# Kernel tuning notes

Hardware: AMD Instinct MI355X
Metric: run time of the kernel (lower is better)

The kernel has to match this reference:

```python
"""Hybrid streaming-encoder trunk: interleaved forgetting-attention / RG-LRU layers, each
wrapped in a Conformer-style macaron pair of half-step SwiGLU FFNs, pre-RMSNorm, one final RMSNorm.

Layer i uses token mixer (i mod 2): 0 -> forgetting attention (FoX), 1 -> Griffin RG-LRU block.
Inputs:  x (BATCH, SEQ, D_MODEL) float32 plus stacked per-layer / per-mixer parameters.
Output:  (BATCH, SEQ, D_MODEL).
"""
import jax, jax.numpy as jnp
from jax import lax

D_MODEL = 1024
BATCH = 2
SEQ = 8192
DEPTH = 2

N_MIXERS = 2
N_A = (DEPTH + 1) // 2
N_B = DEPTH // 2
FOX_HEADS = 16
FOX_HEAD_DIM = D_MODEL // FOX_HEADS
Q_BLOCK = 128
RNN_WIDTH = (4 * D_MODEL // 3) // 128 * 128
RNN_BLOCKS = 16
RNN_BLOCK_W = RNN_WIDTH // RNN_BLOCKS
CONV_WIDTH = 4
RG_C = 8.0
D_FF = (8 * D_MODEL // 3 + 255) // 256 * 256
RMS_EPS = 1e-6


def rmsnorm(x, g):
    xf = x.astype(jnp.float32)
    y = xf * lax.rsqrt(jnp.mean(xf * xf, axis=-1, keepdims=True) + RMS_EPS)
    return (y * g.astype(jnp.float32)).astype(x.dtype)


def swiglu(h, w_gu, w_down):
    g, u = jnp.split(h @ w_gu, 2, axis=-1)
    return (jax.nn.silu(g) * u) @ w_down


def forgetting_attention_mixer(h, w_in, b_f, w_out):
    """FoX: softmax attention with logit[t,s] += sum_{s<j<=t} log f_j, causal per frame, no RoPE."""
    B, T, _ = h.shape
    proj = h @ w_in
    q, k, v, f_logit = jnp.split(proj, [D_MODEL, 2 * D_MODEL, 3 * D_MODEL], axis=-1)
    q = q.reshape(B, T, FOX_HEADS, FOX_HEAD_DIM)
    k = k.reshape(B, T, FOX_HEADS, FOX_HEAD_DIM)
    v = v.reshape(B, T, FOX_HEADS, FOX_HEAD_DIM)
    log_f = jax.nn.log_sigmoid(f_logit.astype(jnp.float32) + b_f.astype(jnp.float32))
    F = jnp.transpose(jnp.cumsum(log_f, axis=1), (0, 2, 1))
    scale = FOX_HEAD_DIM ** -0.5
    k_pos = jnp.arange(T)

    def q_block(i):
        start = i * Q_BLOCK
        qb = lax.dynamic_slice_in_dim(q, start, Q_BLOCK, axis=1)
        Fq = lax.dynamic_slice_in_dim(F, start, Q_BLOCK, axis=2)
        s = jnp.einsum('bqhd,bkhd->bhqk', qb, k, preferred_element_type=jnp.float32) * scale
        s = s + Fq[..., :, None] - F[..., None, :]
        q_pos = start + jnp.arange(Q_BLOCK)
        s = jnp.where(k_pos[None, :] <= q_pos[:, None], s, -jnp.inf)
        p = jax.nn.softmax(s, axis=-1)
        return jnp.einsum('bhqk,bkhd->bqhd', p.astype(v.dtype), v)

    out = lax.map(q_block, jnp.arange(T // Q_BLOCK))
    out = jnp.moveaxis(out, 0, 1).reshape(B, T, D_MODEL)
    return out @ w_out


def _lru_combine(c1, c2):
    a1, b1 = c1
    a2, b2 = c2
    return a1 * a2, a2 * b1 + b2


def rglru_mixer(h, w_in, conv_w, conv_b, w_a, b_a, w_i, b_i, lam, w_out):
    """Griffin recurrent block: GeLU gate branch * (causal conv4 -> RG-LRU) branch."""
    B, T, _ = h.shape
    gate_br, rec_br = jnp.split(h @ w_in, 2, axis=-1)
    gate_br = jax.nn.gelu(gate_br)
    xp = jnp.pad(rec_br, ((0, 0), (CONV_WIDTH - 1, 0), (0, 0)))
    xc = conv_b + xp[:, 0:T] * conv_w[0]
    for j in range(1, CONV_WIDTH):
        xc = xc + xp[:, j:j + T] * conv_w[j]
    xb = xc.reshape(B, T, RNN_BLOCKS, RNN_BLOCK_W)
    r = jax.nn.sigmoid((jnp.einsum('btnc,ncd->btnd', xb, w_a).reshape(B, T, RNN_WIDTH) + b_a).astype(jnp.float32))
    gi = jax.nn.sigmoid((jnp.einsum('btnc,ncd->btnd', xb, w_i).reshape(B, T, RNN_WIDTH) + b_i).astype(jnp.float32))
    log_a = -RG_C * r * jax.nn.softplus(-lam.astype(jnp.float32))
    a = jnp.exp(log_a)
    b = jnp.sqrt(-jnp.expm1(2.0 * log_a)) * (gi * xc.astype(jnp.float32))
    _, hs = lax.associative_scan(_lru_combine, (a, b), axis=1)
    y = hs.astype(h.dtype) * gate_br
    return y @ w_out


def _normal(key, shape, fan_in):
    return jax.random.normal(key, shape, jnp.float32) * (fan_in ** -0.5)


def _gain(key, shape):
    return 1.0 + 0.05 * jax.random.normal(key, shape, jnp.float32)


def setup_inputs(seed: int = 0) -> dict:
    key = jax.random.key(seed)
    ks = jax.random.split(key, 24)
    D, R = D_MODEL, RNN_WIDTH
    a0 = jax.random.uniform(ks[20], (N_B, R), jnp.float32, 0.9, 0.999)
    s0 = a0 ** (1.0 / RG_C)
    return {
        "x": jax.random.normal(ks[0], (BATCH, SEQ, D), jnp.float32),
        "ffn1_norm": _gain(ks[1], (DEPTH, D)),
        "ffn1_w_gu": _normal(ks[2], (DEPTH, D, 2 * D_FF), D),
        "ffn1_w_down": _normal(ks[3], (DEPTH, D_FF, D), D_FF),
        "mix_norm": _gain(ks[4], (DEPTH, D)),
        "ffn2_norm": _gain(ks[5], (DEPTH, D)),
        "ffn2_w_gu": _normal(ks[6], (DEPTH, D, 2 * D_FF), D),
        "ffn2_w_down": _normal(ks[7], (DEPTH, D_FF, D), D_FF),
        "fox_w_in": _normal(ks[8], (N_A, D, 3 * D + FOX_HEADS), D),
        "fox_b_f": 2.0 + 0.5 * jax.random.normal(ks[9], (N_A, FOX_HEADS), jnp.float32),
        "fox_w_out": _normal(ks[10], (N_A, D, D), D),
        "lru_w_in": _normal(ks[11], (N_B, D, 2 * R), D),
        "lru_conv_w": _normal(ks[12], (N_B, CONV_WIDTH, R), CONV_WIDTH),
        "lru_conv_b": 0.02 * jax.random.normal(ks[13], (N_B, R), jnp.float32),
        "lru_w_a": _normal(ks[14], (N_B, RNN_BLOCKS, RNN_BLOCK_W, RNN_BLOCK_W), RNN_BLOCK_W),
        "lru_b_a": 0.02 * jax.random.normal(ks[15], (N_B, R), jnp.float32),
        "lru_w_i": _normal(ks[16], (N_B, RNN_BLOCKS, RNN_BLOCK_W, RNN_BLOCK_W), RNN_BLOCK_W),
        "lru_b_i": 0.02 * jax.random.normal(ks[17], (N_B, R), jnp.float32),
        "lru_lambda": jnp.log(s0) - jnp.log1p(-s0),
        "lru_w_out": _normal(ks[18], (N_B, R, D), R),
        "final_norm": _gain(ks[19], (D,)),
    }


def reference(x, ffn1_norm, ffn1_w_gu, ffn1_w_down, mix_norm, ffn2_norm, ffn2_w_gu, ffn2_w_down,
              fox_w_in, fox_b_f, fox_w_out, lru_w_in, lru_conv_w, lru_conv_b, lru_w_a, lru_b_a,
              lru_w_i, lru_b_i, lru_lambda, lru_w_out, final_norm):
    for i in range(DEPTH):
        x = x + 0.5 * swiglu(rmsnorm(x, ffn1_norm[i]), ffn1_w_gu[i], ffn1_w_down[i])
        h = rmsnorm(x, mix_norm[i])
        j = i // N_MIXERS
        if i % N_MIXERS == 0:
            m = forgetting_attention_mixer(h, fox_w_in[j], fox_b_f[j], fox_w_out[j])
        else:
            m = rglru_mixer(h, lru_w_in[j], lru_conv_w[j], lru_conv_b[j], lru_w_a[j], lru_b_a[j],
                            lru_w_i[j], lru_b_i[j], lru_lambda[j], lru_w_out[j])
        x = x + m
        x = x + 0.5 * swiglu(rmsnorm(x, ffn2_norm[i]), ffn2_w_gu[i], ffn2_w_down[i])
    return rmsnorm(x, final_norm)
```

## Files before the change

### kernel.hip

```cpp
#define DUP_PH -1
#define DUP_SYNC 0
#include <hip/hip_runtime.h>
#include <hip/hip_cooperative_groups.h>
#include <cstdio>
#include <cstdint>
namespace cg = cooperative_groups;
__device__ __forceinline__ int otid() { int t = (int)threadIdx.x; asm volatile("" : "+v"(t)); return t; }
__device__ __forceinline__ int osgpr(int v) { asm volatile("" : "+s"(v)); return v; }
namespace pg8 {
#define PG8_LAS __attribute__((address_space(3)))
typedef unsigned short bf16_t;
typedef short bf16x8 __attribute__((ext_vector_type(8)));
typedef float f32x4 __attribute__((ext_vector_type(4)));
typedef unsigned u32x4 __attribute__((ext_vector_type(4)));
constexpr int BM = 256, BK = 64, HALF = 128, HTB = HALF * BK * 2  , STAGE_BYTES = 8 * HTB, NXCD = 8, WGM = 8;

__host__ __device__ __forceinline__ int lds_byte(int r, int c) { const int st = (r >> 4) * 2 + (c >> 5), rr = r & 15, cc = c & 31, ob = rr * 64 + cc * 2; return st * 1024 + (ob ^ (((ob >> 9) & 1) << 5)); }
__host__ __device__ __forceinline__ void stage_rc(int b, int& R, int& C) { const int st = b / 1024, sb = b % 1024, swz = sb ^ (((sb >> 9) & 1) << 5); R = (st >> 1) * 16 + swz / 64; C = (st & 1) * 32 + (swz % 64) / 2; }
__host__ __device__ __forceinline__ int perm32(int rho) { const int n = rho >> 4, i = rho & 15; return 8 * (i >> 2) + 4 * n + (i & 3); }

struct Unit { int pm, pn; };
struct Gemm { const bf16_t* A; const bf16_t* Bt; int M, N, K; };

struct StaticOrder {
// ... 41 lines not shown
                for (int bj = 0; bj < 2; ++bj) { f32x4 v0 = acc[ai][bj][m][0] + bv[bj][0], v1 = acc[ai][bj][m][1] + bv[bj][1];
                    if (ACT == 1) { f32x2 a = gelu_pk((f32x2){v0[0], v0[1]}), b = gelu_pk((f32x2){v0[2], v0[3]}), c = gelu_pk((f32x2){v1[0], v1[1]}), d = gelu_pk((f32x2){v1[2], v1[3]});
                        v0 = (f32x4){a.x, a.y, b.x, b.y}; v1 = (f32x4){c.x, c.y, d.x, d.y}; }
                    v0 = v0 * sc; v1 = v1 * sc; u32x4 w; w.x = cvt_pk_bf16(v0[0], v0[1]); w.y = cvt_pk_bf16(v0[2], v0[3]); w.z = cvt_pk_bf16(v1[0], v1[1]); w.w = cvt_pk_bf16(v1[2], v1[3]);
                    *(u32x4*)(rowp + bj * HALF) = w; } }
    }
};

typedef unsigned u32x2 __attribute__((ext_vector_type(2)));
__device__ __forceinline__ float rstd_row(const float* ss, int row) {
    const float s = __hip_atomic_load(ss + row, __ATOMIC_RELAXED, __HIP_MEMORY_SCOPE_AGENT);
    return 1.0f / sqrtf(s * (1.0f / 1024.0f) + 1e-6f);
}
__device__ __forceinline__ float fast_sigmoid(float v) { return __builtin_amdgcn_rcpf(1.0f + __builtin_amdgcn_exp2f(-1.4426950408889634f * v)); }
struct EpiSwiGLU {
    static constexpr bool PERM = true, AFTER_DRAIN = false;
    bf16_t* H; const float* ss;
    __device__ __forceinline__ void operator()(const f32x4 (&acc)[2][2][4][2], const Unit& u, int wr, int wc, int fr, int fq) const {
        const int hc0 = u.pn * 128 + wc * 32 + 8 * fq;
#pragma unroll
        for (int ai = 0; ai < 2; ++ai)
#pragma unroll
            for (int m = 0; m < 4; ++m) { const int row = u.pm * BM + ai * HALF + wr * 64 + m * 16 + fr; const float rs = rstd_row(ss, row);
                float hv[8];
#pragma unroll
                for (int n = 0; n < 2; ++n)
#pragma unroll
                    for (int e = 0; e < 4; ++e) { const float g = acc[ai][0][m][n][e] * rs, uu = acc[ai][1][m][n][e] * rs; hv[4 * n + e] = g * fast_sigmoid(g) * uu; }
                u32x4 w; w.x = cvt_pk_bf16(hv[0], hv[1]); w.y = cvt_pk_bf16(hv[2], hv[3]); w.z = cvt_pk_bf16(hv[4], hv[5]); w.w = cvt_pk_bf16(hv[6], hv[7]);
                *(u32x4*)(H + (size_t)row * 2816 + hc0) = w; }
    }
};
struct EpiResid {
    static constexpr bool PERM = false, AFTER_DRAIN = false;
    const float* xin; float* xout; bf16_t* xb; float* ss; float alpha;
    __device__ __forceinline__ void operator()(const f32x4 (&acc)[2][2][4][2], const Unit& u, int wr, int wc, int fr, int fq) const {
        const int col0 = u.pn * BM + wc * 32 + 4 * fq;
#pragma unroll
        for (int ai = 0; ai < 2; ++ai)
#pragma unroll
            for (int m = 0; m < 4; ++m) { const int row = u.pm * BM + ai * HALF + wr * 64 + m * 16 + fr; const size_t off = (size_t)row * 1024 + col0; float s = 0.f;
#pragma unroll
                for (int bj = 0; bj < 2; ++bj)
#pragma unroll
                    for (int n = 0; n < 2; ++n) { const f32x4 xi = *(const f32x4*)(xin + off + bj * HALF + n * 16); const f32x4 o = xi + acc[ai][bj][m][n] * alpha;
                        *(f32x4*)(xout + off + bj * HALF + n * 16) = o; s += (o[0] * o[0] + o[1] * o[1]) + (o[2] * o[2] + o[3] * o[3]);
                        u32x2 w; w.x = cvt_pk_bf16(o[0], o[1]); w.y = cvt_pk_bf16(o[2], o[3]); *(u32x2*)(xb + off + bj * HALF + n * 16) = w; }
                s += __shfl_xor(s, 16); s += __shfl_xor(s, 32);
                if (fq == 0) __hip_atomic_fetch_add(ss + row, s, __ATOMIC_RELAXED, __HIP_MEMORY_SCOPE_AGENT); }
    }
};
struct EpiQKV {
    static constexpr bool PERM = true, AFTER_DRAIN = false;
    bf16_t* Q; size_t split_stride; const float* ss; float scale0; float* nrm;
    __device__ __forceinline__ void operator()(const f32x4 (&acc)[2][2][4][2], const Unit& u, int wr, int wc, int fr, int fq) const {
        int colt = u.pn * BM; const int t = colt >> 10; bf16_t* base = Q + (size_t)t * split_stride; colt -= t << 10; const float sc = (t == 0) ? scale0 : 1.f;
        const int col0 = colt + wc * 32 + 8 * fq; float mx[2][2] = {{0.f, 0.f}, {0.f, 0.f}};
#pragma unroll
        for (int ai = 0; ai < 2; ++ai)
#pragma unroll
            for (int m = 0; m < 4; ++m) { const int row = u.pm * BM + ai * HALF + wr * 64 + m * 16 + fr; const float rs = rstd_row(ss, row) * sc; bf16_t* rowp = base + (size_t)row * 1024 + col0;
#pragma unroll
                for (int bj = 0; bj < 2; ++bj) { const f32x4 v0 = acc[ai][bj][m][0] * rs, v1 = acc[ai][bj][m][1] * rs;
                    { float q = (v0[0] * v0[0] + v0[1] * v0[1]) + (v0[2] * v0[2] + v0[3] * v0[3]) + (v1[0] * v1[0] + v1[1] * v1[1]) + (v1[2] * v1[2] + v1[3] * v1[3]);
                      q += __shfl_xor(q, 16); q += __shfl_xor(q, 32); mx[ai][bj] = fmaxf(mx[ai][bj], q); }
                    u32x4 w; w.x = cvt_pk_bf16(v0[0], v0[1]); w.y = cvt_pk_bf16(v0[2], v0[3]); w.z = cvt_pk_bf16(v1[0], v1[1]); w.w = cvt_pk_bf16(v1[2], v1[3]);
                    *(u32x4*)(rowp + bj * HALF) = w; } }
        if (t < 2) {
#pragma unroll
            for (int ai = 0; ai < 2; ++ai)
#pragma unroll
                for (int bj = 0; bj < 2; ++bj) { float q = mx[ai][bj]; q = fmaxf(q, __shfl_xor(q, 1)); q = fmaxf(q, __shfl_xor(q, 2)); q = fmaxf(q, __shfl_xor(q, 4)); q = fmaxf(q, __shfl_xor(q, 8));
                    const int head = (colt + bj * HALF + wc * 32) >> 6, rt = (u.pm * BM + ai * HALF + wr * 64) >> 6;
                    if (fr == 0 && fq == 0) nrm[(((size_t)t * 16 + head) * 256 + rt) * 2 + (wc & 1)] = q; } }
    }
};
__device__ __forceinline__ float gelu_tanh(float v) { const float u2 = 1.5957691216057308f * (v + 0.044715f * v * v * v); return v * fast_sigmoid(u2); }
struct EpiLruIn {
    static constexpr bool PERM = true, AFTER_DRAIN = false;
    bf16_t* GATE; bf16_t* REC; const float* ss;
// ... 472 lines not shown
        }
    }
    __syncthreads();
}

constexpr size_t WS_BAR = 7 * MiB, BAR_BYTES = 16384;
constexpr int MISC_OFF = 131072 + 320;
struct Args { const float* in[21]; float* out; unsigned char* ws; int ph_lo, ph_hi; };
enum { I_X = 0, I_F1N, I_F1GU, I_F1D, I_MIXN, I_F2N, I_F2GU, I_F2D, I_FOXIN, I_FOXBF, I_FOXOUT, I_LIN, I_LCW, I_LCB, I_LWA, I_LBA, I_LWI, I_LBI, I_LLAM, I_LOUT, I_FINN };

template <bool GU> __device__ __forceinline__ void tr_item(const float* W, int ldw, int K, int nblk, const float* gain, bf16* WT, LAS float* scr, int item, int lane) {
    const int kb = item / nblk, nb = item - kb * nblk, k0 = 64 * kb, n0 = 32 * nb;
#pragma unroll 8
    for (int i = 0; i < 32; ++i) { const int kk = 2 * i + (lane >> 5); float w = W[(size_t)(k0 + kk) * ldw + n0 + (lane & 31)]; if (gain) w *= gain[k0 + kk]; scr[kk * 33 + (lane & 31)] = w; }
    asm volatile("s_waitcnt lgkmcnt(0)" ::: "memory");
    int row0 = n0;
    if (GU) { const int c = (n0 < FF) ? n0 : n0 - FF; row0 = 256 * (c >> 7) + (c & 127) + ((n0 < FF) ? 0 : 128); }
    const int c8 = lane & 7;
#pragma unroll
    for (int j = 0; j < 4; ++j) { const int n = (lane >> 3) + 8 * j; const LAS float* s = scr + (8 * c8) * 33 + n;
        v4u o; o.x = pk2(s[0 * 33], s[1 * 33]); o.y = pk2(s[2 * 33], s[3 * 33]); o.z = pk2(s[4 * 33], s[5 * 33]); o.w = pk2(s[6 * 33], s[7 * 33]);
        *(v4u*)(WT + (size_t)(row0 + n) * K + k0 + 8 * c8) = o; }
    asm volatile("s_waitcnt lgkmcnt(0)" ::: "memory");
}

template <class Epi> __device__ __forceinline__ void run_gemm(LAS unsigned char* lds, const bf16* A, const bf16* Bt, int N, int K, const Epi& E) {
    pg8::Gemm g{A, Bt, M, N, K}; pg8::StaticOrder S; S.init(M, N, osgpr((int)gridDim.x), osgpr((int)blockIdx.x));
    pg8::gemm_phase<Epi, pg8::StaticOrder, PG8_ALIGN, PG8_SP2>(lds, g, S, E);
}

__device__ __forceinline__ float expm1_small(float x) {
    float p = 1.0f / 5040.0f; p = p * x + 1.0f / 720.0f; p = p * x + 1.0f / 120.0f; p = p * x + 1.0f / 24.0f; p = p * x + 1.0f / 6.0f; p = p * x + 0.5f; p = p * x + 1.0f; return p * x;
}
template <bool PASSB> __device__ __forceinline__ void lru_phase(LAS unsigned char* L, const Args& args, int vcu, int G, int tid, bf16* YOUT) {
    const int lane = tid & 63, wave = __builtin_amdgcn_readfirstlane(tid >> 6), fr = lane & 15, fq = lane >> 4;
    LAS bf16* Wt = (LAS bf16*)(L);
    LAS bf16* xcb = (LAS bf16*)(L + 33280);
    LAS float* xcf = (LAS float*)(L + 46592);
    LAS float* Aa = (LAS float*)(L + 67072);
    LAS float* Bb = (LAS float*)(L + 87552);
    LAS bf16* recs = (LAS bf16*)(L + 108032);
    LAS float* sub = (LAS float*)(L + 118752);
    LAS float* carry = (LAS float*)(L + 121312);
    LAS float* cst = (LAS float*)(L + 121632);
    unsigned char* ws = args.ws;
    const bf16* Wg = (const bf16*)(ws + WS_WLG); const float* sp = (const float*)(ws + WS_SP);
    const bf16* GATE = (const bf16*)(ws + WS_BIG); const bf16* REC = (const bf16*)(ws + WS_BIG + 40 * MiB);
    f32x2* SUM = (f32x2*)(ws + WS_LSUM);
    const int n = vcu & 15, ustep = G >> 4, u0 = vcu >> 4;
    unsigned zero = 0u; asm volatile("" : "+v"(zero));
    const int rr0 = tid / 10, pc0 = tid - rr0 * 10, rr1 = (tid + 512) / 10, pc1 = (tid + 512) - rr1 * 10;
#define LRU_REC_LOAD(uu, q0_, q1_) do { const int b_ = (uu) >> 7, t0_ = ((uu) & 127) * 64; q0_ = (v4u){zero, zero, zero, zero}; q1_ = q0_; \
        if (t0_ - 3 + rr0 >= 0) q0_ = *(const v4u*)(REC + ((size_t)b_ * T + t0_ - 3 + rr0) * R + n * 80 + pc0 * 8); \
        if (tid + 512 < 670) q1_ = *(const v4u*)(REC + ((size_t)b_ * T + t0_ - 3 + rr1) * R + n * 80 + pc1 * 8); } while (0)
#define LRU_SUM_LOAD(uu, sq_) do { const int b_ = (uu) >> 7, j_ = (uu) & 127, lo_ = (j_ < ustep) ? 0 : j_ - ustep; const f32x2* S_ = SUM + ((size_t)b_ * 128) * R + n * 80 + tid; \
        _Pragma("unroll") for (int i_ = 0; i_ < 16; ++i_) { sq_[i_] = (f32x2){1.f, 0.f}; if (tid < 80 && lo_ + i_ < j_) sq_[i_] = S_[(size_t)(lo_ + i_) * R]; } } while (0)
    v4u rq0, rq1; f32x2 sq[16];
    LRU_REC_LOAD(u0, rq0, rq1);
    if (PASSB) LRU_SUM_LOAD(u0, sq);
    for (int p = tid; p < 1920; p += 512) { const int row = p / 12, pc = p - row * 12; *(LAS v4u*)(Wt + row * 104 + pc * 8) = *(const v4u*)(Wg + (size_t)(n * 160 + row) * 96 + pc * 8); }
    if (tid < 128) { const int row = tid >> 1, pc = tid & 1; *(LAS v4u*)(xcb + row * 104 + 80 + pc * 8) = (v4u){zero, zero, zero, zero}; }
    if (tid < 80) { const int c = n * 80 + tid;
        cst[0 * 80 + tid] = args.in[I_LCW][0 * R + c]; cst[1 * 80 + tid] = args.in[I_LCW][1 * R + c]; cst[2 * 80 + tid] = args.in[I_LCW][2 * R + c]; cst[3 * 80 + tid] = args.in[I_LCW][3 * R + c];
        cst[4 * 80 + tid] = args.in[I_LCB][c]; cst[5 * 80 + tid] = args.in[I_LBA][c]; cst[6 * 80 + tid] = args.in[I_LBI][c]; cst[7 * 80 + tid] = sp[c]; }
    float hc = 0.f;
    for (int u = u0; u < 256; u += ustep) {
        const int b = u >> 7, j = u & 127, t0 = j * 64; const size_t rowg0 = (size_t)b * T + t0;
        *(LAS v4u*)(recs + rr0 * 80 + pc0 * 8) = rq0; if (tid + 512 < 670) *(LAS v4u*)(recs + rr1 * 80 + pc1 * 8) = rq1;
        if (PASSB && tid < 80) { if (j < ustep) hc = 0.f;
#pragma unroll
            for (int i = 0; i < 16; ++i) hc = sq[i].x * hc + sq[i].y;
            carry[tid] = hc; }
        v4u gq0 = (v4u){zero, zero, zero, zero}, gq1 = gq0;
        if (PASSB) { gq0 = *(const v4u*)(GATE + (rowg0 + rr0) * R + n * 80 + pc0 * 8); if (tid + 512 < 640) gq1 = *(const v4u*)(GATE + (rowg0 + rr1) * R + n * 80 + pc1 * 8); }
        if (u + ustep < 256) { LRU_REC_LOAD(u + ustep, rq0, rq1); if (PASSB) LRU_SUM_LOAD(u + ustep, sq); }
        __syncthreads();
#pragma unroll
        for (int i = 0; i < 10; ++i) { const int idx = tid + 512 * i, t = idx / 80, c = idx - t * 80;
            float x = cst[4 * 80 + c];
#pragma unroll
            for (int jj = 0; jj < 4; ++jj) x += cst[jj * 80 + c] * bf2f(recs[(t + jj) * 80 + c]);
            xcf[t * 80 + c] = x; xcb[t * 104 + c] = (bf16)f2bf(x); }
        __syncthreads();
        { const int mt = wave & 3, ct0 = (wave >> 2) ? 3 : 0, ct1 = (wave >> 2) ? 5 : 3, tok = 16 * mt + fr;
            for (int ct = ct0; ct < ct1; ++ct) { f32x4 ga = (f32x4){0.f, 0.f, 0.f, 0.f}, gi = ga;
#pragma unroll
                for (int kk = 0; kk < 3; ++kk) { const bf16x8 xf = *(const LAS bf16x8*)(xcb + tok * 104 + 32 * kk + 8 * fq);
                    const bf16x8 wa = *(const LAS bf16x8*)(Wt + (16 * ct + fr) * 104 + 32 * kk + 8 * fq), wi = *(const LAS bf16x8*)(Wt + (80 + 16 * ct + fr) * 104 + 32 * kk + 8 * fq);
                    ga = __builtin_amdgcn_mfma_f32_16x16x32_bf16(wa, xf, ga, 0, 0, 0); gi = __builtin_amdgcn_mfma_f32_16x16x32_bf16(wi, xf, gi, 0, 0, 0); }
                const int ch0 = 16 * ct + 4 * fq; const f32x4 xv = *(const LAS f32x4*)(xcf + tok * 80 + ch0);
                const f32x4 bav = *(const LAS f32x4*)(cst + 5 * 80 + ch0), biv = *(const LAS f32x4*)(cst + 6 * 80 + ch0), spv = *(const LAS f32x4*)(cst + 7 * 80 + ch0); f32x4 av, bv;
#pragma unroll
                for (int e = 0; e < 4; ++e) {
                    const float r = pg8::fast_sigmoid(ga[e] + bav[e]), ig = pg8::fast_sigmoid(gi[e] + biv[e]);
                    const float la = -8.0f * r * spv[e]; float a, om;
                    if (la > -0.125f) { a = 1.0f + expm1_small(la); om = -expm1_small(2.0f * la); } else { a = expf(la); om = -expm1f(2.0f * la); }
                    av[e] = a; bv[e] = __builtin_amdgcn_sqrtf(om) * (ig * xv[e]); }
                *(LAS f32x4*)(Aa + tok * 80 + ch0) = av; *(LAS f32x4*)(Bb + tok * 80 + ch0) = bv; } }
        __syncthreads();
        const int ch = tid % 80, s = tid / 80;
        if (tid < 320) { float Ap = 1.f, Bp = 0.f;
#pragma unroll
            for (int tt = 0; tt < 16; ++tt) { const int t = 16 * s + tt; const float a = Aa[t * 80 + ch], bb = Bb[t * 80 + ch]; Ap *= a; Bp = a * Bp + bb; }
            sub[(s * 80 + ch) * 2] = Ap; sub[(s * 80 + ch) * 2 + 1] = Bp; }
        __syncthreads();
        if (!PASSB) {
            if (tid < 80) { float Ap = 1.f, Bp = 0.f;
#pragma unroll
                for (int s2 = 0; s2 < 4; ++s2) { const float a = sub[(s2 * 80 + tid) * 2], bb = sub[(s2 * 80 + tid) * 2 + 1]; Ap *= a; Bp = a * Bp + bb; }
                SUM[((size_t)b * 128 + j) * R + n * 80 + tid] = (f32x2){Ap, Bp}; }
        } else {
            if (tid < 320) { float h = carry[ch];
                for (int s2 = 0; s2 < s; ++s2) h = sub[(s2 * 80 + ch) * 2] * h + sub[(s2 * 80 + ch) * 2 + 1];
#pragma unroll
                for (int tt = 0; tt < 16; ++tt) { const int t = 16 * s + tt; h = Aa[t * 80 + ch] * h + Bb[t * 80 + ch]; Bb[t * 80 + ch] = h; } }
            __syncthreads();
#define LRU_OUT(rr_, pc_, gv) do { const f32x4 h0 = *(const LAS f32x4*)(Bb + (rr_) * 80 + (pc_) * 8), h1 = *(const LAS f32x4*)(Bb + (rr_) * 80 + (pc_) * 8 + 4); v4u o; \
                o.x = pk2(h0[0] * bf2f((unsigned short)(gv.x & 0xffffu)), h0[1] * bf2f((unsigned short)(gv.x >> 16))); o.y = pk2(h0[2] * bf2f((unsigned short)(gv.y & 0xffffu)), h0[3] * bf2f((unsigned short)(gv.y >> 16))); \
                o.z = pk2(h1[0] * bf2f((unsigned short)(gv.z & 0xffffu)), h1[1] * bf2f((unsigned short)(gv.z >> 16))); o.w = pk2(h1[2] * bf2f((unsigned short)(gv.w & 0xffffu)), h1[3] * bf2f((unsigned short)(gv.w >> 16))); \
                *(v4u*)(YOUT + (rowg0 + (rr_)) * R + n * 80 + (pc_) * 8) = o; } while (0)
            LRU_OUT(rr0, pc0, gq0); if (tid + 512 < 640) LRU_OUT(rr1, pc1, gq1);
#undef LRU_OUT
        }
        __syncthreads();
    }
#undef LRU_REC_LOAD
#undef LRU_SUM_LOAD
}

__device__ __forceinline__ void p0_prologue(LAS unsigned char* lds, const Args& args, int vcu, int G, int tid) {
    const int lane = tid & 63, wave = __builtin_amdgcn_readfirstlane(tid >> 6);
    unsigned char* ws = args.ws;
    LAS float* scr = (LAS float*)(lds + wave * 16384);
    const int gw = vcu * NWAVES + wave, NGW = G * NWAVES;
    constexpr int I_GU = (D / 64) * (NGU / 32), I_DN = (FF / 64) * (D / 32), I_QKV = (D / 64) * (NQKV / 32), I_WO = (D / 64) * (D / 32), I_LI = (D / 64) * (2 * R / 32), I_LO = (R / 64) * (D / 32);
    constexpr int NITEMS = 4 * I_GU + 4 * I_DN + I_QKV + I_WO + I_LI + I_LO;
#define TR_DECODE(it_, W_, gn_, WT_, ldw_, K_, nblk_, gu_, r_) do { int q_ = (it_); gu_ = 0; gn_ = nullptr; \
        if (q_ < 4 * I_GU) { const int f = q_ / I_GU; q_ -= f * I_GU; const int layer = f >> 1; \
            W_ = ((f & 1) ? args.in[I_F2GU] : args.in[I_F1GU]) + (size_t)layer * D * NGU; gn_ = ((f & 1) ? args.in[I_F2N] : args.in[I_F1N]) + layer * D; \
            WT_ = (bf16*)(ws + WS_WGU + f * WGU_BYTES); ldw_ = NGU; K_ = D; nblk_ = NGU / 32; gu_ = 1; } \
        else if ((q_ -= 4 * I_GU) < 4 * I_DN) { const int f = q_ / I_DN; q_ -= f * I_DN; const int layer = f >> 1; \
            W_ = ((f & 1) ? args.in[I_F2D] : args.in[I_F1D]) + (size_t)layer * FF * D; WT_ = (bf16*)(ws + WS_WD + f * WD_BYTES); ldw_ = D; K_ = FF; nblk_ = D / 32; } \
        else if ((q_ -= 4 * I_DN) < I_QKV) { W_ = args.in[I_FOXIN]; gn_ = args.in[I_MIXN]; WT_ = (bf16*)(ws + WS_WQKV); ldw_ = NFOX; K_ = D; nblk_ = NQKV / 32; } \
        else if ((q_ -= I_QKV) < I_WO) { W_ = args.in[I_FOXOUT]; WT_ = (bf16*)(ws + WS_WO); ldw_ = D; K_ = D; nblk_ = D / 32; } \
        else if ((q_ -= I_WO) < I_LI) { W_ = args.in[I_LIN]; gn_ = args.in[I_MIXN] + D; WT_ = (bf16*)(ws + WS_WLIN); ldw_ = 2 * R; K_ = D; nblk_ = 2 * R / 32; } \
        else { q_ -= I_LI; W_ = args.in[I_LOUT]; WT_ = (bf16*)(ws + WS_WLOUT); ldw_ = D; K_ = R; nblk_ = D / 32; } \
        r_ = q_; } while (0)
#define TR_LOAD(v_, W_, ldw_, nblk_, r_) do { const int kb_ = (r_) / (nblk_), nb_ = (r_) - kb_ * (nblk_); const float* p_ = (W_) + (size_t)(64 * kb_ + (lane >> 3)) * (ldw_) + 32 * nb_ + 4 * (lane & 7); \
        _Pragma("unroll") for (int i_ = 0; i_ < 8; ++i_) v_[i_] = *(const f32x4*)(p_ + (size_t)(8 * i_) * (ldw_)); } while (0)
    {
        const float* W = nullptr; const float* gn = nullptr; bf16* WT = nullptr; int ldw = 0, K = 0, nblk = 1, gu = 0, r = 0; f32x4 cur[8];
        int it = gw;
        if (it < NITEMS) { TR_DECODE(it, W, gn, WT, ldw, K, nblk, gu, r); TR_LOAD(cur, W, ldw, nblk, r); }
        while (it < NITEMS) {
            const int itn = it + NGW; const float* Wn = nullptr; const float* gnn = nullptr; bf16* WTn = nullptr; int ldwn = 0, Kn = 0, nblkn = 1, gun = 0, rn = 0; f32x4 nxt[8];
            if (itn < NITEMS) { TR_DECODE(itn, Wn, gnn, WTn, ldwn, Kn, nblkn, gun, rn); TR_LOAD(nxt, Wn, ldwn, nblkn, rn); }
            const int kb = r / nblk, nb = r - kb * nblk, k0 = 64 * kb, n0 = 32 * nb;
#pragma unroll
            for (int i = 0; i < 8; ++i) { const int kk = 8 * i + (lane >> 3); const float g = gn ? gn[k0 + kk] : 1.0f; LAS float* sp_ = scr + kk * 33 + 4 * (lane & 7);
                sp_[0] = cur[i][0] * g; sp_[1] = cur[i][1] * g; sp_[2] = cur[i][2] * g; sp_[3] = cur[i][3] * g; }
// ... 83 lines not shown
    if (threadIdx.x < 16) ((LAS unsigned*)(lds + MISC_OFF))[threadIdx.x] = 0u;
    __syncthreads();
    XcdBarrier xbar = xcd_barrier_post((unsigned*)(args.ws + WS_BAR), (volatile LAS unsigned*)(lds + MISC_OFF));
    unsigned char* ws = args.ws;
    float* ssb = (float*)(ws + WS_SS); bf16* XB = (bf16*)(ws + WS_XB);
    bf16* HB = (bf16*)(ws + WS_BIG); bf16* QB_ = (bf16*)(ws + WS_BIG); bf16* KB = (bf16*)(ws + WS_BIG + 32 * MiB); bf16* VB = (bf16*)(ws + WS_BIG + 64 * MiB);
    bf16* GATE = (bf16*)(ws + WS_BIG); bf16* REC = (bf16*)(ws + WS_BIG + 40 * MiB);
    for (int pp = args.ph_lo; pp < args.ph_hi; ++pp) {
        int ph = pp; bool dummy = false;
        if (DUP_PH >= 0) { dummy = (pp == DUP_PH); ph = (pp <= DUP_PH) ? pp : pp - 1; }
        const int tid = otid(), G = osgpr((int)gridDim.x), bx = osgpr((int)blockIdx.x);
        const int vcu = (G % 8 == 0) ? (bx % 8) * (G / 8) + bx / 8 : bx;
        int kind = 0, f = 0, ssi = 0; const bf16* A = XB; const bf16* Bt = nullptr; int K = D; const float* xin = args.out; float alpha = 1.f;
        switch (ph) {
            case 0: kind = 0; break;
            case 1: kind = 1; f = 0; ssi = 0; break;
            case 2: kind = 2; A = HB; Bt = (const bf16*)(ws + WS_WD + 0 * WD_BYTES); K = FF; xin = args.in[I_X]; alpha = 0.5f; ssi = 1; break;
            case 3: kind = 3; break;
            case 4: kind = 4; break;
            case 5: kind = 2; A = QB_; Bt = (const bf16*)(ws + WS_WO); K = D; alpha = 1.f; ssi = 2; break;
            case 6: kind = 1; f = 1; ssi = 2; break;
            case 7: kind = 2; A = HB; Bt = (const bf16*)(ws + WS_WD + 1 * WD_BYTES); K = FF; alpha = 0.5f; ssi = 3; break;
            case 8: kind = 1; f = 2; ssi = 3; break;
            case 9: kind = 2; A = HB; Bt = (const bf16*)(ws + WS_WD + 2 * WD_BYTES); K = FF; alpha = 0.5f; ssi = 4; break;
            case 10: kind = 5; break;
            case 11: kind = 6; break;
            case 12: kind = 7; break;
            case 13: kind = 2; A = GATE; Bt = (const bf16*)(ws + WS_WLOUT); K = R; alpha = 1.f; ssi = 5; break;
            case 14: kind = 1; f = 3; ssi = 5; break;
            case 15: kind = 2; A = HB; Bt = (const bf16*)(ws + WS_WD + 3 * WD_BYTES); K = FF; alpha = 0.5f; ssi = 6; break;
            default: kind = 8; break;
        }
        if (dummy) { alpha = 0.f; if (kind == 2) ssi = 7; }
        bf16* const OB = dummy ? (bf16*)(ws + 218 * MiB) : QB_; bf16* const YB = dummy ? (bf16*)(ws + WS_BIG + 80 * MiB) : GATE;
        if (KON(0) && kind == 0) { p0_prologue(lds, args, vcu, G, tid); }
        else if (KON(1) && kind == 1) { pg8::EpiSwiGLU E{HB, ssb + (size_t)ssi * M}; run_gemm(lds, XB, (const bf16*)(ws + WS_WGU + f * WGU_BYTES), NGU, D, E); }
        else if (KON(2) && kind == 2) { pg8::EpiResid E{xin, args.out, XB, ssb + (size_t)ssi * M, alpha}; run_gemm(lds, A, Bt, D, K, E); }
        else if (KON(3) && kind == 3) { pg8::EpiQKV E{QB_, (size_t)M * D, ssb + 1 * M, attn_body::C2, (float*)(ws + WS_NRM)}; run_gemm(lds, XB, (const bf16*)(ws + WS_WQKV), NQKV, D, E); flogit_phase(args, vcu, G, tid); }
        else if (KON(4) && kind == 4) {
            LAS float* Gl = (LAS float*)(lds + 86016); LAS float* wsum = (LAS float*)(lds + 86016 + 32768); LAS unsigned* tsw = (LAS unsigned*)(lds + 86016 + 32768 + 64);
            for (int item = vcu; item < 256; item += G) { const int bh = item >> 3, s = item & 7;
                attn_cumsum((const float*)(ws + WS_LOGF) + (size_t)bh * T, Gl, wsum, tid);
                for (int i = 0; i < 4; ++i) { const int qb = (i == 0) ? s : (i == 1) ? 15 - s : (i == 2) ? 16 + s : 31 - s;
                    const int hd = bh & 15, bb = bh >> 4, NTu = 4 * qb + 4, q0 = 256 * qb; const float* nq = (const float*)(ws + WS_NRM) + ((size_t)hd * 256 + bb * 128) * 2; const float* nk = nq + (size_t)16 * 256 * 2;
                    if (tid == 0) tsw[0] = (unsigned)(NTu - 4);
                    __syncthreads();
                    if (tid < 128 && tid < NTu - 4) { float qn2 = 0.f;
#pragma unroll
                        for (int r4 = 0; r4 < 4; ++r4) qn2 = fmaxf(qn2, nq[(4 * qb + r4) * 2] + nq[(4 * qb + r4) * 2 + 1]);
                        const float kn2 = nk[tid * 2] + nk[tid * 2 + 1]; const float bound = 1.01f * sqrtf(qn2 * kn2) + Gl[q0] - Gl[64 * tid + 63];
                        if (!(bound < -190.f)) atomicMin((unsigned*)tsw, (unsigned)tid); }
                    __syncthreads();
                    const int tstart = __builtin_amdgcn_readfirstlane((int)tsw[0]) & ~1;
                    attn_body::attn_unit<8>(bh >> 4, bh & 15, qb, (const attn_body::bf16*)QB_, (const attn_body::bf16*)KB, (const attn_body::bf16*)VB, (attn_body::bf16*)OB, (char*)lds_raw, (attn_body::lds_fptr)Gl, tstart); }
                __syncthreads(); }
        }
        else if (KON(5) && kind == 5) { pg8::EpiLruIn E{GATE, REC, ssb + 4 * M}; run_gemm(lds, XB, (const bf16*)(ws + WS_WLIN), 2 * R, D, E); }
        else if (KON(6) && kind == 6) { lru_phase<false>(lds, args, vcu, G, tid, YB); }
        else if (KON(7) && kind == 7) { lru_phase<true>(lds, args, vcu, G, tid, YB); }
        else if (KON(8)) { const int lane = tid & 63, wave = tid >> 6, gw = vcu * NWAVES + wave, NGW = G * NWAVES; const float* ss = ssb + 6 * M; const f32x4* gn = (const f32x4*)args.in[I_FINN] + lane;
            for (int m = gw; m < M; m += NGW) { const float rs = pg8::rstd_row(ss, m); f32x4* xr = (f32x4*)(args.out + (size_t)m * D) + lane;
#pragma unroll
                for (int j = 0; j < 4; ++j) { const f32x4 v = xr[64 * j]; xr[64 * j] = v * rs * gn[64 * j]; } } }
        if (pp + 1 < args.ph_hi) { if (pp == args.ph_lo) grid.sync(); else xcd_barrier(xbar); if (DUP_SYNC) xcd_barrier(xbar); }
    }
}

#ifndef MK_PER_PHASE_LAUNCH
#define MK_PER_PHASE_LAUNCH 0
#endif
extern "C" void kernel_launch(void* const* d_in, const int* in_sizes, int n_in, void* d_out, int out_size, void* d_ws, size_t ws_size, hipStream_t stream) {
    static int grid = 0;
    if (grid == 0) {
        if (n_in != 21 || in_sizes[0] != M * D || out_size != M * D || ws_size < WS_END) { fprintf(stderr, "kernel_launch: unexpected shapes (n_in %d, in0 %d, out %d, ws %zu); nothing launched\n", n_in, n_in > 0 ? in_sizes[0] : -1, out_size, ws_size); grid = -1; return; }
        int dev = 0, cus = 0, per_cu = 0;
        if (hipGetDevice(&dev) != hipSuccess || hipDeviceGetAttribute(&cus, hipDeviceAttributeMultiprocessorCount, dev) != hipSuccess) { grid = -1; return; }
        if (hipFuncSetAttribute((const void*)fwd_megakernel, hipFuncAttributeMaxDynamicSharedMemorySize, LDS_BYTES) != hipSuccess) { fprintf(stderr, "kernel_launch: hipFuncSetAttribute failed\n"); grid = -1; return; }
        if (hipOccupancyMaxActiveBlocksPerMultiprocessor(&per_cu, (const void*)fwd_megakernel, NWAVES * 64, LDS_BYTES) != hipSuccess || per_cu < 1) { fprintf(stderr, "kernel_launch: occupancy query says %d blocks per CU\n", per_cu); per_cu = 1; }
        (void)hipGetLastError();
        grid = cus * per_cu;
        if (grid != 256) fprintf(stderr, "kernel_launch: grid %d (this kernel's static unit orders assume 256 workgroups)\n", grid);
    }
    if (grid < 0) return;
    Args a{};
    for (int i = 0; i < 21; ++i) a.in[i] = (const float*)d_in[i];
    a.out = (float*)d_out; a.ws = (unsigned char*)d_ws;
    if (hipMemsetAsync((unsigned char*)d_ws + WS_BAR, 0, BAR_BYTES, stream) != hipSuccess) { fprintf(stderr, "kernel_launch: memset of the barrier words failed\n"); return; }
#if MK_PER_PHASE_LAUNCH
    for (int ph = 0; ph < N_PHASES; ++ph) { a.ph_lo = ph; a.ph_hi = ph + 1; hipLaunchKernelGGL(fwd_megakernel, dim3(grid), dim3(NWAVES * 64), LDS_BYTES, stream, a); }
#else
    a.ph_lo = 0; a.ph_hi = N_PHASES + ((DUP_PH >= 0) ? 1 : 0);
    void* kargs[] = {&a};
// ... 5 lines not shown
```

Measured before the change: 1.982 ms.

## Split RG-LRU scan so pass B only applies carry correction to stored partial outputs

The RG-LRU scan's first pass now computes the full local chunk recurrence. It writes both the gated local hidden state and the gated cumulative decay product to workspace, along with chunk summaries. The second pass no longer recomputes the convolution, gates and recurrence; it only loads these two tensors plus the carry and forms y_local + P*carry. This removes duplicated gate and scan work at the cost of extra bf16 traffic and some precision loss from storing intermediates in bf16. Separately, the residual GEMM epilogue switches to the permuted accumulator layout so stores become 8-wide contiguous vectors.

```diff
diff --git a/kernel.hip b/kernel.hip
--- a/kernel.hip
+++ b/kernel.hip
@@ -97,20 +97,23 @@
     }
 };
 struct EpiResid {
-    static constexpr bool PERM = false, AFTER_DRAIN = false;
+    static constexpr bool PERM = true, AFTER_DRAIN = false;
     const float* xin; float* xout; bf16_t* xb; float* ss; float alpha;
     __device__ __forceinline__ void operator()(const f32x4 (&acc)[2][2][4][2], const Unit& u, int wr, int wc, int fr, int fq) const {
-        const int col0 = u.pn * BM + wc * 32 + 4 * fq;
+        const int col0 = u.pn * BM + wc * 32 + 8 * fq;
 #pragma unroll
         for (int ai = 0; ai < 2; ++ai)
 #pragma unroll
             for (int m = 0; m < 4; ++m) { const int row = u.pm * BM + ai * HALF + wr * 64 + m * 16 + fr; const size_t off = (size_t)row * 1024 + col0; float s = 0.f;
-#pragma unroll
-                for (int bj = 0; bj < 2; ++bj)
-#pragma unroll
-                    for (int n = 0; n < 2; ++n) { const f32x4 xi = *(const f32x4*)(xin + off + bj * HALF + n * 16); const f32x4 o = xi + acc[ai][bj][m][n] * alpha;
-                        *(f32x4*)(xout + off + bj * HALF + n * 16) = o; s += (o[0] * o[0] + o[1] * o[1]) + (o[2] * o[2] + o[3] * o[3]);
-                        u32x2 w; w.x = cvt_pk_bf16(o[0], o[1]); w.y = cvt_pk_bf16(o[2], o[3]); *(u32x2*)(xb + off + bj * HALF + n * 16) = w; }
+                f32x4 xi[2][2];
+#pragma unroll
+                for (int bj = 0; bj < 2; ++bj) { xi[bj][0] = *(const f32x4*)(xin + off + bj * HALF); xi[bj][1] = *(const f32x4*)(xin + off + bj * HALF + 4); }
+#pragma unroll
+                for (int bj = 0; bj < 2; ++bj) { const f32x4 o0 = xi[bj][0] + acc[ai][bj][m][0] * alpha, o1 = xi[bj][1] + acc[ai][bj][m][1] * alpha;
+                    *(f32x4*)(xout + off + bj * HALF) = o0; *(f32x4*)(xout + off + bj * HALF + 4) = o1;
+                    s += (o0[0] * o0[0] + o0[1] * o0[1]) + (o0[2] * o0[2] + o0[3] * o0[3]) + (o1[0] * o1[0] + o1[1] * o1[1]) + (o1[2] * o1[2] + o1[3] * o1[3]);
+                    u32x4 w; w.x = cvt_pk_bf16(o0[0], o0[1]); w.y = cvt_pk_bf16(o0[2], o0[3]); w.z = cvt_pk_bf16(o1[0], o1[1]); w.w = cvt_pk_bf16(o1[2], o1[3]);
+                    *(u32x4*)(xb + off + bj * HALF) = w; }
                 s += __shfl_xor(s, 16); s += __shfl_xor(s, 32);
                 if (fq == 0) __hip_atomic_fetch_add(ss + row, s, __ATOMIC_RELAXED, __HIP_MEMORY_SCOPE_AGENT); }
     }
@@ -649,7 +652,7 @@
 __device__ __forceinline__ float expm1_small(float x) {
     float p = 1.0f / 5040.0f; p = p * x + 1.0f / 720.0f; p = p * x + 1.0f / 120.0f; p = p * x + 1.0f / 24.0f; p = p * x + 1.0f / 6.0f; p = p * x + 0.5f; p = p * x + 1.0f; return p * x;
 }
-template <bool PASSB> __device__ __forceinline__ void lru_phase(LAS unsigned char* L, const Args& args, int vcu, int G, int tid, bf16* YOUT) {
+__device__ __forceinline__ void lru_passA(LAS unsigned char* L, const Args& args, int vcu, int G, int tid) {
     const int lane = tid & 63, wave = __builtin_amdgcn_readfirstlane(tid >> 6), fr = lane & 15, fq = lane >> 4;
     LAS bf16* Wt = (LAS bf16*)(L);
     LAS bf16* xcb = (LAS bf16*)(L + 33280);
@@ -658,11 +661,10 @@
     LAS float* Bb = (LAS float*)(L + 87552);
     LAS bf16* recs = (LAS bf16*)(L + 108032);
     LAS float* sub = (LAS float*)(L + 118752);
-    LAS float* carry = (LAS float*)(L + 121312);
     LAS float* cst = (LAS float*)(L + 121632);
     unsigned char* ws = args.ws;
     const bf16* Wg = (const bf16*)(ws + WS_WLG); const float* sp = (const float*)(ws + WS_SP);
-    const bf16* GATE = (const bf16*)(ws + WS_BIG); const bf16* REC = (const bf16*)(ws + WS_BIG + 40 * MiB);
+    bf16* GATE = (bf16*)(ws + WS_BIG); const bf16* REC = (const bf16*)(ws + WS_BIG + 40 * MiB); bf16* PG = (bf16*)(ws + WS_BIG + 80 * MiB);
     f32x2* SUM = (f32x2*)(ws + WS_LSUM);
     const int n = vcu & 15, ustep = G >> 4, u0 = vcu >> 4;
     unsigned zero = 0u; asm volatile("" : "+v"(zero));
@@ -670,27 +672,19 @@
 #define LRU_REC_LOAD(uu, q0_, q1_) do { const int b_ = (uu) >> 7, t0_ = ((uu) & 127) * 64; q0_ = (v4u){zero, zero, zero, zero}; q1_ = q0_; \
         if (t0_ - 3 + rr0 >= 0) q0_ = *(const v4u*)(REC + ((size_t)b_ * T + t0_ - 3 + rr0) * R + n * 80 + pc0 * 8); \
         if (tid + 512 < 670) q1_ = *(const v4u*)(REC + ((size_t)b_ * T + t0_ - 3 + rr1) * R + n * 80 + pc1 * 8); } while (0)
-#define LRU_SUM_LOAD(uu, sq_) do { const int b_ = (uu) >> 7, j_ = (uu) & 127, lo_ = (j_ < ustep) ? 0 : j_ - ustep; const f32x2* S_ = SUM + ((size_t)b_ * 128) * R + n * 80 + tid; \
-        _Pragma("unroll") for (int i_ = 0; i_ < 16; ++i_) { sq_[i_] = (f32x2){1.f, 0.f}; if (tid < 80 && lo_ + i_ < j_) sq_[i_] = S_[(size_t)(lo_ + i_) * R]; } } while (0)
-    v4u rq0, rq1; f32x2 sq[16];
+    v4u rq0, rq1;
     LRU_REC_LOAD(u0, rq0, rq1);
-    if (PASSB) LRU_SUM_LOAD(u0, sq);
     for (int p = tid; p < 1920; p += 512) { const int row = p / 12, pc = p - row * 12; *(LAS v4u*)(Wt + row * 104 + pc * 8) = *(const v4u*)(Wg + (size_t)(n * 160 + row) * 96 + pc * 8); }
     if (tid < 128) { const int row = tid >> 1, pc = tid & 1; *(LAS v4u*)(xcb + row * 104 + 80 + pc * 8) = (v4u){zero, zero, zero, zero}; }
     if (tid < 80) { const int c = n * 80 + tid;
         cst[0 * 80 + tid] = args.in[I_LCW][0 * R + c]; cst[1 * 80 + tid] = args.in[I_LCW][1 * R + c]; cst[2 * 80 + tid] = args.in[I_LCW][2 * R + c]; cst[3 * 80 + tid] = args.in[I_LCW][3 * R + c];
         cst[4 * 80 + tid] = args.in[I_LCB][c]; cst[5 * 80 + tid] = args.in[I_LBA][c]; cst[6 * 80 + tid] = args.in[I_LBI][c]; cst[7 * 80 + tid] = sp[c]; }
-    float hc = 0.f;
     for (int u = u0; u < 256; u += ustep) {
         const int b = u >> 7, j = u & 127, t0 = j * 64; const size_t rowg0 = (size_t)b * T + t0;
         *(LAS v4u*)(recs + rr0 * 80 + pc0 * 8) = rq0; if (tid + 512 < 670) *(LAS v4u*)(recs + rr1 * 80 + pc1 * 8) = rq1;
-        if (PASSB && tid < 80) { if (j < ustep) hc = 0.f;
-#pragma unroll
-            for (int i = 0; i < 16; ++i) hc = sq[i].x * hc + sq[i].y;
-            carry[tid] = hc; }
-        v4u gq0 = (v4u){zero, zero, zero, zero}, gq1 = gq0;
-        if (PASSB) { gq0 = *(const v4u*)(GATE + (rowg0 + rr0) * R + n * 80 + pc0 * 8); if (tid + 512 < 640) gq1 = *(const v4u*)(GATE + (rowg0 + rr1) * R + n * 80 + pc1 * 8); }
-        if (u + ustep < 256) { LRU_REC_LOAD(u + ustep, rq0, rq1); if (PASSB) LRU_SUM_LOAD(u + ustep, sq); }
+        v4u gq0, gq1 = (v4u){zero, zero, zero, zero};
+        gq0 = *(const v4u*)(GATE + (rowg0 + rr0) * R + n * 80 + pc0 * 8); if (tid + 512 < 640) gq1 = *(const v4u*)(GATE + (rowg0 + rr1) * R + n * 80 + pc1 * 8);
+        if (u + ustep < 256) LRU_REC_LOAD(u + ustep, rq0, rq1);
         __syncthreads();
 #pragma unroll
         for (int i = 0; i < 10; ++i) { const int idx = tid + 512 * i, t = idx / 80, c = idx - t * 80;
@@ -721,28 +715,60 @@
             for (int tt = 0; tt < 16; ++tt) { const int t = 16 * s + tt; const float a = Aa[t * 80 + ch], bb = Bb[t * 80 + ch]; Ap *= a; Bp = a * Bp + bb; }
             sub[(s * 80 + ch) * 2] = Ap; sub[(s * 80 + ch) * 2 + 1] = Bp; }
         __syncthreads();
-        if (!PASSB) {
-            if (tid < 80) { float Ap = 1.f, Bp = 0.f;
-#pragma unroll
-                for (int s2 = 0; s2 < 4; ++s2) { const float a = sub[(s2 * 80 + tid) * 2], bb = sub[(s2 * 80 + tid) * 2 + 1]; Ap *= a; Bp = a * Bp + bb; }
-                SUM[((size_t)b * 128 + j) * R + n * 80 + tid] = (f32x2){Ap, Bp}; }
-        } else {
-            if (tid < 320) { float h = carry[ch];
-                for (int s2 = 0; s2 < s; ++s2) h = sub[(s2 * 80 + ch) * 2] * h + sub[(s2 * 80 + ch) * 2 + 1];
-#pragma unroll
-                for (int tt = 0; tt < 16; ++tt) { const int t = 16 * s + tt; h = Aa[t * 80 + ch] * h + Bb[t * 80 + ch]; Bb[t * 80 + ch] = h; } }
-            __syncthreads();
-#define LRU_OUT(rr_, pc_, gv) do { const f32x4 h0 = *(const LAS f32x4*)(Bb + (rr_) * 80 + (pc_) * 8), h1 = *(const LAS f32x4*)(Bb + (rr_) * 80 + (pc_) * 8 + 4); v4u o; \
-                o.x = pk2(h0[0] * bf2f((unsigned short)(gv.x & 0xffffu)), h0[1] * bf2f((unsigned short)(gv.x >> 16))); o.y = pk2(h0[2] * bf2f((unsigned short)(gv.y & 0xffffu)), h0[3] * bf2f((unsigned short)(gv.y >> 16))); \
-                o.z = pk2(h1[0] * bf2f((unsigned short)(gv.z & 0xffffu)), h1[1] * bf2f((unsigned short)(gv.z >> 16))); o.w = pk2(h1[2] * bf2f((unsigned short)(gv.w & 0xffffu)), h1[3] * bf2f((unsigned short)(gv.w >> 16))); \
-                *(v4u*)(YOUT + (rowg0 + (rr_)) * R + n * 80 + (pc_) * 8) = o; } while (0)
-            LRU_OUT(rr0, pc0, gq0); if (tid + 512 < 640) LRU_OUT(rr1, pc1, gq1);
+        if (tid < 320) { float h = 0.f, Pp = 1.f;
+            for (int s2 = 0; s2 < s; ++s2) { const float a = sub[(s2 * 80 + ch) * 2]; h = a * h + sub[(s2 * 80 + ch) * 2 + 1]; Pp *= a; }
+#pragma unroll
+            for (int tt = 0; tt < 16; ++tt) { const int t = 16 * s + tt; const float a = Aa[t * 80 + ch]; h = a * h + Bb[t * 80 + ch]; Pp *= a; Bb[t * 80 + ch] = h; Aa[t * 80 + ch] = Pp; }
+            if (s == 3) SUM[((size_t)b * 128 + j) * R + n * 80 + ch] = (f32x2){Pp, h}; }
+        __syncthreads();
+#define LRU_OUT(rr_, pc_, gv) do { const f32x4 h0 = *(const LAS f32x4*)(Bb + (rr_) * 80 + (pc_) * 8), h1 = *(const LAS f32x4*)(Bb + (rr_) * 80 + (pc_) * 8 + 4); \
+            const f32x4 p0 = *(const LAS f32x4*)(Aa + (rr_) * 80 + (pc_) * 8), p1 = *(const LAS f32x4*)(Aa + (rr_) * 80 + (pc_) * 8 + 4); \
+            const float g0 = bf2f((unsigned short)(gv.x & 0xffffu)), g1 = bf2f((unsigned short)(gv.x >> 16)), g2 = bf2f((unsigned short)(gv.y & 0xffffu)), g3 = bf2f((unsigned short)(gv.y >> 16)); \
+            const float g4 = bf2f((unsigned short)(gv.z & 0xffffu)), g5 = bf2f((unsigned short)(gv.z >> 16)), g6 = bf2f((unsigned short)(gv.w & 0xffffu)), g7 = bf2f((unsigned short)(gv.w >> 16)); \
+            v4u o, q; o.x = pg8::cvt_pk_bf16(h0[0] * g0, h0[1] * g1); o.y = pg8::cvt_pk_bf16(h0[2] * g2, h0[3] * g3); o.z = pg8::cvt_pk_bf16(h1[0] * g4, h1[1] * g5); o.w = pg8::cvt_pk_bf16(h1[2] * g6, h1[3] * g7); \
+            q.x = pg8::cvt_pk_bf16(p0[0] * g0, p0[1] * g1); q.y = pg8::cvt_pk_bf16(p0[2] * g2, p0[3] * g3); q.z = pg8::cvt_pk_bf16(p1[0] * g4, p1[1] * g5); q.w = pg8::cvt_pk_bf16(p1[2] * g6, p1[3] * g7); \
+            const size_t off_ = (rowg0 + (rr_)) * R + n * 80 + (pc_) * 8; *(v4u*)(GATE + off_) = o; *(v4u*)(PG + off_) = q; } while (0)
+        LRU_OUT(rr0, pc0, gq0); if (tid + 512 < 640) LRU_OUT(rr1, pc1, gq1);
 #undef LRU_OUT
-        }
         __syncthreads();
     }
 #undef LRU_REC_LOAD
-#undef LRU_SUM_LOAD
+}
+__device__ __forceinline__ void lru_passB(LAS unsigned char* L, const Args& args, int vcu, int G, int tid, bf16* YOUT) {
+    LAS float* carry = (LAS float*)(L);
+    unsigned char* ws = args.ws;
+    const bf16* YL = (const bf16*)(ws + WS_BIG); const bf16* PG = (const bf16*)(ws + WS_BIG + 80 * MiB); const f32x2* SUM = (const f32x2*)(ws + WS_LSUM);
+    const int n = vcu & 15, ustep = G >> 4, u0 = vcu >> 4;
+    unsigned zero = 0u; asm volatile("" : "+v"(zero));
+    const int rr0 = tid / 10, pc0 = tid - rr0 * 10, rr1 = (tid + 512) / 10, pc1 = (tid + 512) - rr1 * 10;
+#define LRU_B_LOAD(uu, y0_, y1_, p0_, p1_, sq_) do { const int b_ = (uu) >> 7, j_ = (uu) & 127, lo_ = (j_ < ustep) ? 0 : j_ - ustep; const size_t r0_ = (size_t)b_ * T + j_ * 64; \
+        y0_ = *(const v4u*)(YL + (r0_ + rr0) * R + n * 80 + pc0 * 8); p0_ = *(const v4u*)(PG + (r0_ + rr0) * R + n * 80 + pc0 * 8); y1_ = (v4u){zero, zero, zero, zero}; p1_ = y1_; \
+        if (tid + 512 < 640) { y1_ = *(const v4u*)(YL + (r0_ + rr1) * R + n * 80 + pc1 * 8); p1_ = *(const v4u*)(PG + (r0_ + rr1) * R + n * 80 + pc1 * 8); } \
+        const f32x2* S_ = SUM + ((size_t)b_ * 128) * R + n * 80 + tid; \
+        _Pragma("unroll") for (int i_ = 0; i_ < 16; ++i_) { sq_[i_] = (f32x2){1.f, 0.f}; if (tid < 80 && lo_ + i_ < j_) sq_[i_] = S_[(size_t)(lo_ + i_) * R]; } } while (0)
+#define LRU_B_OUT(rr_, pc_, yv, pv) do { const f32x4 c0 = *(const LAS f32x4*)(carry + (pc_) * 8), c1 = *(const LAS f32x4*)(carry + (pc_) * 8 + 4); v4u o; \
+        o.x = pg8::cvt_pk_bf16(bf2f((unsigned short)(yv.x & 0xffffu)) + bf2f((unsigned short)(pv.x & 0xffffu)) * c0[0], bf2f((unsigned short)(yv.x >> 16)) + bf2f((unsigned short)(pv.x >> 16)) * c0[1]); \
+        o.y = pg8::cvt_pk_bf16(bf2f((unsigned short)(yv.y & 0xffffu)) + bf2f((unsigned short)(pv.y & 0xffffu)) * c0[2], bf2f((unsigned short)(yv.y >> 16)) + bf2f((unsigned short)(pv.y >> 16)) * c0[3]); \
+        o.z = pg8::cvt_pk_bf16(bf2f((unsigned short)(yv.z & 0xffffu)) + bf2f((unsigned short)(pv.z & 0xffffu)) * c1[0], bf2f((unsigned short)(yv.z >> 16)) + bf2f((unsigned short)(pv.z >> 16)) * c1[1]); \
+        o.w = pg8::cvt_pk_bf16(bf2f((unsigned short)(yv.w & 0xffffu)) + bf2f((unsigned short)(pv.w & 0xffffu)) * c1[2], bf2f((unsigned short)(yv.w >> 16)) + bf2f((unsigned short)(pv.w >> 16)) * c1[3]); \
+        *(v4u*)(YOUT + (rowg0 + (rr_)) * R + n * 80 + (pc_) * 8) = o; } while (0)
+    v4u y0, y1, p0, p1; f32x2 sq[16];
+    LRU_B_LOAD(u0, y0, y1, p0, p1, sq);
+    float hc = 0.f;
+    for (int u = u0; u < 256; u += ustep) {
+        const int b = u >> 7, j = u & 127; const size_t rowg0 = (size_t)b * T + j * 64;
+        if (tid < 80) { if (j < ustep) hc = 0.f;
+#pragma unroll
+            for (int i = 0; i < 16; ++i) hc = sq[i].x * hc + sq[i].y;
+            carry[tid] = hc; }
+        const v4u cy0 = y0, cy1 = y1, cp0 = p0, cp1 = p1;
+        if (u + ustep < 256) LRU_B_LOAD(u + ustep, y0, y1, p0, p1, sq);
+        __syncthreads();
+        LRU_B_OUT(rr0, pc0, cy0, cp0); if (tid + 512 < 640) LRU_B_OUT(rr1, pc1, cy1, cp1);
+        __syncthreads();
+    }
+#undef LRU_B_LOAD
+#undef LRU_B_OUT
 }
 
 __device__ __forceinline__ void p0_prologue(LAS unsigned char* lds, const Args& args, int vcu, int G, int tid) {
@@ -892,7 +918,7 @@
             default: kind = 8; break;
         }
         if (dummy) { alpha = 0.f; if (kind == 2) ssi = 7; }
-        bf16* const OB = dummy ? (bf16*)(ws + 218 * MiB) : QB_; bf16* const YB = dummy ? (bf16*)(ws + WS_BIG + 80 * MiB) : GATE;
+        bf16* const OB = dummy ? (bf16*)(ws + 218 * MiB) : QB_; bf16* const YB = dummy ? REC : GATE;
         if (KON(0) && kind == 0) { p0_prologue(lds, args, vcu, G, tid); }
         else if (KON(1) && kind == 1) { pg8::EpiSwiGLU E{HB, ssb + (size_t)ssi * M}; run_gemm(lds, XB, (const bf16*)(ws + WS_WGU + f * WGU_BYTES), NGU, D, E); }
         else if (KON(2) && kind == 2) { pg8::EpiResid E{xin, args.out, XB, ssb + (size_t)ssi * M, alpha}; run_gemm(lds, A, Bt, D, K, E); }
@@ -916,8 +942,8 @@
                 __syncthreads(); }
         }
         else if (KON(5) && kind == 5) { pg8::EpiLruIn E{GATE, REC, ssb + 4 * M}; run_gemm(lds, XB, (const bf16*)(ws + WS_WLIN), 2 * R, D, E); }
-        else if (KON(6) && kind == 6) { lru_phase<false>(lds, args, vcu, G, tid, YB); }
-        else if (KON(7) && kind == 7) { lru_phase<true>(lds, args, vcu, G, tid, YB); }
+        else if (KON(6) && kind == 6) { lru_passA(lds, args, vcu, G, tid); }
+        else if (KON(7) && kind == 7) { lru_passB(lds, args, vcu, G, tid, YB); }
         else if (KON(8)) { const int lane = tid & 63, wave = tid >> 6, gw = vcu * NWAVES + wave, NGW = G * NWAVES; const float* ss = ssb + 6 * M; const f32x4* gn = (const f32x4*)args.in[I_FINN] + lane;
             for (int m = gw; m < M; m += NGW) { const float rs = pg8::rstd_row(ss, m); f32x4* xr = (f32x4*)(args.out + (size_t)m * D) + lane;
 #pragma unroll
```

Measured after the change: 1.938 ms. 2.2% less time.
